# Kernel optimization log

Measured on AMD Instinct MI355X. Metric: run time of the kernel, lower is better.

Reference implementation:

```python
"""One layer of a hybrid decoder trunk (Hymba-style parallel head groups).

Per layer:
  h  = RMSNorm(x)
  [diff-attn q/k/v | retention q/k/v/gate] = h @ W_in   (one combined projection)
  A  = differential attention (4 heads, ALiBi, causal) -> per-head RMSNorm * (1 - lambda_init)
  R  = multi-scale retention (4 heads, chunkwise recurrent, causal) -> per-head RMSNorm * swish(gate)
  x  = x + concat(A, R) @ W_o
  x  = x + CrossAttn(RMSNorm(x), RMSNorm(mem))   (4 heads over 256 memory tokens)
  x  = x + SwiGLU(RMSNorm(x))
out = RMSNorm_final(x)

Inputs: x (BATCH, SEQ, D_MODEL), mem (BATCH, 256, D_MODEL), per-layer weights stacked on a
leading DEPTH axis. Output: (BATCH, SEQ, D_MODEL).
"""
import math
import jax, jax.numpy as jnp
from jax import lax
import numpy as np

D_MODEL = 2048
BATCH = 4
SEQ = 2048
DEPTH = 1

MEM_LEN = 256
DA_HEADS = 4
DA_HEAD_DIM = 128
DA_V_DIM = 2 * DA_HEAD_DIM
RET_HEADS = 4
RET_QK_DIM = 128
RET_V_DIM = 256
MIX_WIDTH = DA_HEADS * DA_V_DIM + RET_HEADS * RET_V_DIM
COL_SIZES = (
    DA_HEADS * 2 * DA_HEAD_DIM,
    DA_HEADS * 2 * DA_HEAD_DIM,
    DA_HEADS * DA_V_DIM,
    RET_HEADS * RET_QK_DIM,
    RET_HEADS * RET_QK_DIM,
    RET_HEADS * RET_V_DIM,
    RET_HEADS * RET_V_DIM,
)
IN_COLS = sum(COL_SIZES)
XATTN_HEADS = 4
XATTN_HEAD_DIM = D_MODEL // XATTN_HEADS
D_FF = ((8 * D_MODEL + 3 * 256 - 1) // (3 * 256)) * 256
BLOCK = 128
CHUNK = 128
NORM_EPS = 1e-6
NEG_INF = -1e30


def rmsnorm(x, g=None, eps=NORM_EPS):
    x32 = x.astype(jnp.float32)
    y = x32 * lax.rsqrt(jnp.mean(x32 * x32, axis=-1, keepdims=True) + eps)
    if g is not None:
        y = y * g.astype(jnp.float32)
    return y.astype(x.dtype)


def alibi_slopes(n_heads):
    return jnp.asarray(2.0 ** (-8.0 * np.arange(1, n_heads + 1) / n_heads), dtype=jnp.float32)


def retention_log_gammas(n_heads):
    return jnp.asarray(np.log(1.0 - 2.0 ** (-5.0 - np.arange(n_heads))), dtype=jnp.float32)


def split_cols(p):
    out, start = [], 0
    for size in COL_SIZES:
        out.append(p[..., start:start + size])
        start += size
    return out


def diff_attention(q, k, v, lam, slopes):
    """q, k: (B,S,H,2,d); v: (B,S,H,2d); causal, ALiBi on both maps. -> (B,S,H,2d)"""
    b, s, h, _, d = q.shape
    nb = s // BLOCK
    scale = d ** -0.5
    qb = q.reshape(b, nb, BLOCK, h, 2, d).transpose(1, 0, 2, 3, 4, 5)
    kpos = jnp.arange(s)
    lam32 = lam.astype(jnp.float32)

    def one_block(args):
        qi, i = args
        qpos = i * BLOCK + jnp.arange(BLOCK)
        sc = jnp.einsum('bqhcd,bkhcd->bhcqk', qi, k).astype(jnp.float32) * scale
        dist = (qpos[:, None] - kpos[None, :]).astype(jnp.float32)
        bias = -slopes[:, None, None, None] * dist
        sc = jnp.where(dist >= 0, sc + bias, NEG_INF)
        p = jax.nn.softmax(sc, axis=-1)
        a = p[:, :, 0] - lam32 * p[:, :, 1]
        return jnp.einsum('bhqk,bkhe->bqhe', a.astype(v.dtype), v)

    out = lax.map(one_block, (qb, jnp.arange(nb)))
    return out.transpose(1, 0, 2, 3, 4).reshape(b, s, h, v.shape[-1])


def retention(q, k, v, log_gamma):
    """Chunkwise-recurrent multi-scale retention. q,k: (B,S,H,dk); v: (B,S,H,dv) -> (B,S,H,dv)"""
    b, s, h, dk = q.shape
    dv = v.shape[-1]
    n = s // CHUNK
    f32 = jnp.float32
    qc = q.astype(f32).reshape(b, n, CHUNK, h, dk).transpose(1, 0, 2, 3, 4)
    kc = (k.astype(f32) * dk ** -0.5).reshape(b, n, CHUNK, h, dk).transpose(1, 0, 2, 3, 4)
    vc = v.astype(f32).reshape(b, n, CHUNK, h, dv).transpose(1, 0, 2, 3, 4)
    idx = jnp.arange(CHUNK, dtype=f32)
    diff = idx[:, None] - idx[None, :]
    intra = jnp.where(diff >= 0, jnp.exp(log_gamma[:, None, None] * jnp.maximum(diff, 0.0)), 0.0)
    q_decay = jnp.exp(log_gamma[None, :] * (idx[:, None] + 1.0))[None, :, :, None]
    k_decay = jnp.exp(log_gamma[None, :] * (CHUNK - 1.0 - idx[:, None]))[None, :, :, None]
    chunk_decay = jnp.exp(log_gamma * CHUNK)[None, :, None, None]

    def step(state, inp):
        qi, ki, vi = inp
        scores = jnp.einsum('bihd,bjhd->bhij', qi, ki) * intra
        inner = jnp.einsum('bhij,bjhe->bihe', scores, vi)
        cross = jnp.einsum('bihd,bhde->bihe', qi, state) * q_decay
        new_state = state * chunk_decay + jnp.einsum('bjhd,bjhe->bhde', ki * k_decay, vi)
        return new_state, inner + cross

    state0 = jnp.zeros((b, h, dk, dv), f32)
    _, out = lax.scan(step, state0, (qc, kc, vc))
    return out.transpose(1, 0, 2, 3, 4).reshape(b, s, h, dv).astype(q.dtype)


def setup_inputs(seed: int = 0) -> dict:
    key = jax.random.key(seed)
    ks = jax.random.split(key, 24)
    f32 = jnp.float32

    def w(k, shape, fan_in):
        return jax.random.normal(k, shape, f32) * fan_in ** -0.5

    def gain(k, shape):
        return 1.0 + 0.02 * jax.random.normal(k, shape, f32)

    return {
        "x": jax.random.normal(ks[0], (BATCH, SEQ, D_MODEL), f32),
        "mem": jax.random.normal(ks[1], (BATCH, MEM_LEN, D_MODEL), f32),
        "norm_mix_g": gain(ks[2], (DEPTH, D_MODEL)),
        "w_in": w(ks[3], (DEPTH, D_MODEL, IN_COLS), D_MODEL),
        "lambda_q1": 0.1 * jax.random.normal(ks[4], (DEPTH, DA_HEAD_DIM), f32),
        "lambda_k1": 0.1 * jax.random.normal(ks[5], (DEPTH, DA_HEAD_DIM), f32),
        "lambda_q2": 0.1 * jax.random.normal(ks[6], (DEPTH, DA_HEAD_DIM), f32),
        "lambda_k2": 0.1 * jax.random.normal(ks[7], (DEPTH, DA_HEAD_DIM), f32),
        "da_subln_g": gain(ks[8], (DEPTH, DA_V_DIM)),
        "w_o": w(ks[9], (DEPTH, MIX_WIDTH, D_MODEL), MIX_WIDTH),
        "norm_x_g": gain(ks[10], (DEPTH, D_MODEL)),
        "norm_mem_g": gain(ks[11], (DEPTH, D_MODEL)),
        "w_xq": w(ks[12], (DEPTH, D_MODEL, D_MODEL), D_MODEL),
        "w_xk": w(ks[13], (DEPTH, D_MODEL, D_MODEL), D_MODEL),
        "w_xv": w(ks[14], (DEPTH, D_MODEL, D_MODEL), D_MODEL),
        "w_xo": w(ks[15], (DEPTH, D_MODEL, D_MODEL), D_MODEL),
        "norm_ffn_g": gain(ks[16], (DEPTH, D_MODEL)),
        "w_gate": w(ks[17], (DEPTH, D_MODEL, D_FF), D_MODEL),
        "w_up": w(ks[18], (DEPTH, D_MODEL, D_FF), D_MODEL),
        "w_down": w(ks[19], (DEPTH, D_FF, D_MODEL), D_FF),
        "norm_f_g": gain(ks[20], (D_MODEL,)),
    }


def reference(x, mem, norm_mix_g, w_in, lambda_q1, lambda_k1, lambda_q2, lambda_k2,
              da_subln_g, w_o, norm_x_g, norm_mem_g, w_xq, w_xk, w_xv, w_xo,
              norm_ffn_g, w_gate, w_up, w_down, norm_f_g):
    b, s, _ = x.shape
    slopes = alibi_slopes(DA_HEADS)
    log_gamma = retention_log_gammas(RET_HEADS)
    for l in range(DEPTH):
        lam_init = 0.8 - 0.6 * math.exp(-0.3 * l)
        h = rmsnorm(x, norm_mix_g[l])
        proj = h @ w_in[l]
        dq, dk, dv, rq, rk, rv, rg = split_cols(proj)
        lam = (jnp.exp(jnp.sum(lambda_q1[l] * lambda_k1[l]))
               - jnp.exp(jnp.sum(lambda_q2[l] * lambda_k2[l])) + lam_init)
        da = diff_attention(dq.reshape(b, s, DA_HEADS, 2, DA_HEAD_DIM),
                            dk.reshape(b, s, DA_HEADS, 2, DA_HEAD_DIM),
                            dv.reshape(b, s, DA_HEADS, DA_V_DIM), lam, slopes)
        da = rmsnorm(da, da_subln_g[l]) * (1.0 - lam_init)
        ret = retention(rq.reshape(b, s, RET_HEADS, RET_QK_DIM),
                        rk.reshape(b, s, RET_HEADS, RET_QK_DIM),
                        rv.reshape(b, s, RET_HEADS, RET_V_DIM), log_gamma)
        ret = rmsnorm(ret).reshape(b, s, RET_HEADS * RET_V_DIM) * jax.nn.silu(rg)
        mixed = jnp.concatenate([da.reshape(b, s, DA_HEADS * DA_V_DIM), ret], axis=-1)
        x = x + mixed @ w_o[l]
        hx = rmsnorm(x, norm_x_g[l])
        hm = rmsnorm(mem, norm_mem_g[l])
        xq = (hx @ w_xq[l]).reshape(b, s, XATTN_HEADS, XATTN_HEAD_DIM)
        xk = (hm @ w_xk[l]).reshape(b, MEM_LEN, XATTN_HEADS, XATTN_HEAD_DIM)
        xv = (hm @ w_xv[l]).reshape(b, MEM_LEN, XATTN_HEADS, XATTN_HEAD_DIM)
        sc = jnp.einsum('bqhd,bkhd->bhqk', xq, xk).astype(jnp.float32) * XATTN_HEAD_DIM ** -0.5
        p = jax.nn.softmax(sc, axis=-1).astype(x.dtype)
        xo = jnp.einsum('bhqk,bkhd->bqhd', p, xv).reshape(b, s, D_MODEL)
        x = x + xo @ w_xo[l]
        hf = rmsnorm(x, norm_ffn_g[l])
        x = x + (jax.nn.silu(hf @ w_gate[l]) * (hf @ w_up[l])) @ w_down[l]
    return rmsnorm(x, norm_f_g)
```

## Files before the change

### kernel.hip

```cpp
#include <hip/hip_runtime.h>
#include <cstdio>
#include <cstdint>
namespace pg8 {
#define PG8_LAS __attribute__((address_space(3)))
typedef unsigned short bf16_t;
typedef short bf16x8 __attribute__((ext_vector_type(8)));
typedef float f32x4 __attribute__((ext_vector_type(4)));
typedef unsigned u32x4 __attribute__((ext_vector_type(4)));
constexpr int BM = 256, BK = 64, HALF = 128, HTB = HALF * BK * 2  , STAGE_BYTES = 8 * HTB, NXCD = 8, WGM = 8;

__host__ __device__ __forceinline__ int lds_byte(int r, int c) { const int st = (r >> 4) * 2 + (c >> 5), rr = r & 15, cc = c & 31, ob = rr * 64 + cc * 2; return st * 1024 + (ob ^ (((ob >> 9) & 1) << 5)); }
__host__ __device__ __forceinline__ void stage_rc(int b, int& R, int& C) { const int st = b / 1024, sb = b % 1024, swz = sb ^ (((sb >> 9) & 1) << 5); R = (st >> 1) * 16 + swz / 64; C = (st & 1) * 32 + (swz % 64) / 2; }
__host__ __device__ __forceinline__ int perm32(int rho) { const int n = rho >> 4, i = rho & 15; return 8 * (i >> 2) + 4 * n + (i & 3); }

struct Unit { int pm, pn; };
struct Gemm { const bf16_t* A; const bf16_t* Bt; int M, N, K; };

struct StaticOrder {
    int nM, nN, nwg, G, c;
    __host__ __device__ void init(int M, int N, int G_, int c_) { nM = M / BM; nN = N / BM; nwg = nM * nN; G = G_; c = c_; }
    __host__ __device__ bool next(int i, Unit& u) const {
        const long L = (long)i * G + c; if (L >= nwg) return false;
        int wgid = (int)L; { const int q = nwg / NXCD, r = nwg % NXCD, xcd = wgid % NXCD, off = wgid / NXCD; wgid = (xcd < r ? xcd * (q + 1) : r * (q + 1) + (xcd - r) * q) + off; }
        const int nig = WGM * nN, gid = wgid / nig, fm = gid * WGM, gsz = (nM - fm) < WGM ? (nM - fm) : WGM;
        u.pm = fm + ((wgid % nig) % gsz); u.pn = (wgid % nig) / gsz; return true;
    }
    __device__ __forceinline__ void a_ready(const Unit&) const {}
    __device__ __forceinline__ void done(const Unit&) const {}
};

__device__ __forceinline__ unsigned cvt_pk_bf16(float lo, float hi) { unsigned r; asm volatile("v_cvt_pk_bf16_f32 %0, %1, %2" : "=v"(r) : "v"(lo), "v"(hi)); return r; }
typedef float f32x2 __attribute__((ext_vector_type(2)));
typedef unsigned u32x2 __attribute__((ext_vector_type(2)));
struct EpiBf16 {
    static constexpr bool PERM = true, AFTER_DRAIN = false;
    bf16_t* O; int ldc;
    __device__ __forceinline__ void operator()(const f32x4 (&acc)[2][2][4][2], const Unit& u, int wr, int wc, int fr, int fq) const {
        const int row0 = u.pm * BM + wr * 64 + fr, col0 = u.pn * BM + wc * 32 + 8 * fq;
#pragma unroll
        for (int ai = 0; ai < 2; ++ai)
#pragma unroll
            for (int m = 0; m < 4; ++m) { bf16_t* rowp = O + (size_t)(row0 + ai * HALF + m * 16) * ldc + col0;
#pragma unroll
                for (int bj = 0; bj < 2; ++bj) { const f32x4 v0 = acc[ai][bj][m][0], v1 = acc[ai][bj][m][1];
                    u32x4 w; w.x = cvt_pk_bf16(v0[0], v0[1]); w.y = cvt_pk_bf16(v0[2], v0[3]); w.z = cvt_pk_bf16(v1[0], v1[1]); w.w = cvt_pk_bf16(v1[2], v1[3]);
                    *(u32x4*)(rowp + bj * HALF) = w; } }
    }
};
struct EpiScaleBf16 {
    static constexpr bool PERM = true, AFTER_DRAIN = false;
    bf16_t* O; int ldc; const float* ssq;
    __device__ __forceinline__ void operator()(const f32x4 (&acc)[2][2][4][2], const Unit& u, int wr, int wc, int fr, int fq) const {
        const int row0 = u.pm * BM + wr * 64 + fr, col0 = u.pn * BM + wc * 32 + 8 * fq;
#pragma unroll
        for (int ai = 0; ai < 2; ++ai)
#pragma unroll
            for (int m = 0; m < 4; ++m) { const int row = row0 + ai * HALF + m * 16; bf16_t* rowp = O + (size_t)row * ldc + col0;
                const float r = 1.0f / sqrtf(ssq[row] * (1.0f / 2048.0f) + 1e-6f);
#pragma unroll
                for (int bj = 0; bj < 2; ++bj) { const f32x4 v0 = acc[ai][bj][m][0] * r, v1 = acc[ai][bj][m][1] * r;
                    u32x4 w; w.x = cvt_pk_bf16(v0[0], v0[1]); w.y = cvt_pk_bf16(v0[2], v0[3]); w.z = cvt_pk_bf16(v1[0], v1[1]); w.w = cvt_pk_bf16(v1[2], v1[3]);
                    *(u32x4*)(rowp + bj * HALF) = w; } }
    }
};
__device__ __forceinline__ float silu_f(float g) { return g * __builtin_amdgcn_rcpf(1.0f + __builtin_amdgcn_exp2f(-1.4426950408889634f * g)); }
struct EpiSwiGLU {
    static constexpr bool PERM = true, AFTER_DRAIN = false;
    bf16_t* O; int ldc; const float* ssq;
    __device__ __forceinline__ void operator()(const f32x4 (&acc)[2][2][4][2], const Unit& u, int wr, int wc, int fr, int fq) const {
        const int row0 = u.pm * BM + wr * 64 + fr, col0 = u.pn * HALF + wc * 32 + 8 * fq;
#pragma unroll
        for (int ai = 0; ai < 2; ++ai)
#pragma unroll
            for (int m = 0; m < 4; ++m) { const int row = row0 + ai * HALF + m * 16; bf16_t* rowp = O + (size_t)row * ldc + col0;
                const float r = 1.0f / sqrtf(ssq[row] * (1.0f / 2048.0f) + 1e-6f);
                float h[8];
#pragma unroll
                for (int n = 0; n < 2; ++n)
#pragma unroll
                    for (int j = 0; j < 4; ++j) { const float g = acc[ai][0][m][n][j] * r, up = acc[ai][1][m][n][j] * r; h[n * 4 + j] = silu_f(g) * up; }
                u32x4 w; w.x = cvt_pk_bf16(h[0], h[1]); w.y = cvt_pk_bf16(h[2], h[3]); w.z = cvt_pk_bf16(h[4], h[5]); w.w = cvt_pk_bf16(h[6], h[7]);
                *(u32x4*)rowp = w; }
    }
};
struct EpiRes {
    static constexpr bool PERM = false, AFTER_DRAIN = false;
    const float* base; float* out; bf16_t* xb; float* ssq; int ldc;
    __device__ __forceinline__ void operator()(const f32x4 (&acc)[2][2][4][2], const Unit& u, int wr, int wc, int fr, int fq) const {
        const int row0 = u.pm * BM + wr * 64 + fr, col0 = u.pn * BM + wc * 32 + 4 * fq;
#pragma unroll
        for (int ai = 0; ai < 2; ++ai)
#pragma unroll
            for (int m = 0; m < 4; ++m) { const int row = row0 + ai * HALF + m * 16; const size_t off = (size_t)row * ldc + col0; float s = 0.f;
#pragma unroll
                for (int bj = 0; bj < 2; ++bj)
#pragma unroll
                    for (int n = 0; n < 2; ++n) { const size_t o2 = off + bj * HALF + n * 16; const f32x4 v = *(const f32x4*)(base + o2) + acc[ai][bj][m][n];
                        *(f32x4*)(out + o2) = v; s += (v[0] * v[0] + v[1] * v[1]) + (v[2] * v[2] + v[3] * v[3]);
                        if (xb) { u32x2 w; w.x = cvt_pk_bf16(v[0], v[1]); w.y = cvt_pk_bf16(v[2], v[3]); *(u32x2*)(xb + o2) = w; } }
                s += __int_as_float(__builtin_amdgcn_ds_swizzle(__float_as_int(s), (16 << 10) | 0x1f)); { auto rr = __builtin_amdgcn_permlane32_swap(__float_as_uint(s), __float_as_uint(s), false, false); s = __uint_as_float(rr[0]) + __uint_as_float(rr[1]); }
                if (fq == 0) atomicAdd(ssq + row, s);
                if (m & 1) asm volatile("" ::: "memory"); }
    }
};
template <class Epi, class Sched, bool ALIGN_EPI = false, bool SP2 = false>
__device__ __forceinline__ void gemm_phase(PG8_LAS unsigned char* lds, const Gemm g, const Sched& S, const Epi& E, const int wave_id) {
    int lane_; asm volatile("v_mbcnt_lo_u32_b32 %0, -1, 0\n\tv_mbcnt_hi_u32_b32 %0, -1, %0" : "=v"(lane_)); const int tid_ = wave_id * 64 + lane_;
    const int tid = tid_, wid = wave_id, lane = tid & 63, wr = wid >> 2, wc = wid & 3, fr = lane & 15, fq = lane >> 4;
    const int K = g.K, nt = K / BK;
    unsigned voffA[2], voffB[2];
#pragma unroll
    for (int i = 0; i < 2; ++i) { int R, C; stage_rc(tid * 16 + i * 8192, R, C); const int Rb = Epi::PERM ? ((R & ~31) + perm32(R & 31)) : R;
        voffA[i] = (unsigned)(R * K + C) * 2u; voffB[i] = (unsigned)(Rb * K + C) * 2u; }
    const size_t kstep = (size_t)(BK * 2);
    const size_t hstep = (size_t)HALF * K * 2;
// ... 136 lines not shown
#define RLX_AGENT __ATOMIC_RELAXED, __HIP_MEMORY_SCOPE_AGENT
#define LDS_WAIT() asm volatile("s_waitcnt lgkmcnt(0)" ::: "memory")
#define VM_WAIT() asm volatile("s_waitcnt vmcnt(0)" ::: "memory")
__device__ __forceinline__ unsigned f2bf(float f) { unsigned u = __builtin_bit_cast(unsigned, f); return (u + 0x7fffu + ((u >> 16) & 1u)) >> 16; }
__device__ __forceinline__ unsigned pk2(float lo, float hi) { return f2bf(lo) | (f2bf(hi) << 16); }
__device__ __forceinline__ float bflo(unsigned w) { return __uint_as_float(w << 16); }
__device__ __forceinline__ float bfhi(unsigned w) { return __uint_as_float(w & 0xffff0000u); }
__device__ __forceinline__ float bf2f(bf16 v) { return __uint_as_float(((unsigned)v) << 16); }

#define XB_TMO      128
#define XB_XCNT(j)  (256  + 64 * (j))
#define XB_XSUB(j)  (1280 + 64 * (j))
#define XB_XGEN(j)  (2304 + 64 * (j))
#define XB_TOP      3328
#define XB_TOPGEN   3392
#define XCD_BAR_WORDS 3456
#define XB_SPIN_CAP (1u << 22)
__device__ __forceinline__ unsigned xb_ld(unsigned* p)              { return __hip_atomic_load(p, __ATOMIC_RELAXED, __HIP_MEMORY_SCOPE_AGENT); }
__device__ __forceinline__ unsigned xb_add(unsigned* p, unsigned v) { return __hip_atomic_fetch_add(p, v, __ATOMIC_RELAXED, __HIP_MEMORY_SCOPE_AGENT); }
__device__ __forceinline__ unsigned xb_xcc_id() { return (unsigned)__builtin_amdgcn_s_getreg((3 << 11) | 20) & 0xFu; }
#define XB_SPIN(cond, bar) do { unsigned _sp = 0; while (cond) { __builtin_amdgcn_s_sleep(1); \
    if ((++_sp & 255u) == 0u) { if (xb_ld(&(bar)[XB_TMO])) break; if (_sp > XB_SPIN_CAP) { atomicAdd(&(bar)[XB_TMO], 1u); break; } } } } while (0)
struct XcdBarrier { unsigned* bar; unsigned x; volatile LAS unsigned* st; };
__device__ __forceinline__ XcdBarrier xcd_barrier_post(unsigned* bar, volatile LAS unsigned* st) {
    XcdBarrier b; b.bar = bar; b.x = xb_xcc_id(); b.st = st;
    if (threadIdx.x == 0) (void)xb_add(&bar[XB_XCNT(b.x)], 1u);
    return b;
}
__device__ __forceinline__ void xcd_barrier_complete(unsigned* bar, unsigned x, unsigned& nloc, unsigned& nx) {
    const unsigned G = gridDim.x * gridDim.y * gridDim.z;
    unsigned sum, cnt, mine, sp = 0u;
    for (;;) {
        sum = 0u; cnt = 0u; mine = 0u;
#pragma unroll
        for (unsigned j = 0; j < 16; ++j) { const unsigned c = xb_ld(&bar[XB_XCNT(j)]); sum += c; cnt += (c > 0u) ? 1u : 0u; mine = (j == x) ? c : mine; }
        if (sum == G) break;
        __builtin_amdgcn_s_sleep(1);
        if ((++sp & 255u) == 0u) { if (xb_ld(&bar[XB_TMO])) break; if (sp > XB_SPIN_CAP) { atomicAdd(&bar[XB_TMO], 1u); break; } }
    }
    nloc = mine > 0u ? mine : 1u; nx = cnt > 0u ? cnt : 1u;
}
__device__ __forceinline__ void xcd_barrier(const XcdBarrier& b) {
    asm volatile("s_waitcnt vmcnt(0)" ::: "memory");
    __syncthreads();
    if (threadIdx.x == 0) {
        unsigned* bar = b.bar;
        __builtin_amdgcn_s_waitcnt(0);
        unsigned nloc = b.st[0], nx = b.st[1];
        if (nloc == 0u) { xcd_barrier_complete(bar, b.x, nloc, nx); b.st[0] = nloc; b.st[1] = nx; }
        const unsigned old = xb_add(&bar[XB_XSUB(b.x)], 1u);
        const unsigned gen = old / nloc;
        if (old + 1u == (gen + 1u) * nloc) {
            __builtin_amdgcn_fence(__ATOMIC_RELEASE, "agent");
            asm volatile("s_waitcnt vmcnt(0)" ::: "memory");
            const unsigned og = xb_add(&bar[XB_TOP], 1u);
            const unsigned tg = og / nx;
            if (og + 1u == (tg + 1u) * nx) xb_add(&bar[XB_TOPGEN], 1u);
            else XB_SPIN(xb_ld(&bar[XB_TOPGEN]) == tg, bar);
            __builtin_amdgcn_fence(__ATOMIC_ACQUIRE, "agent");
            xb_add(&bar[XB_XGEN(b.x)], 1u);
            asm volatile("s_waitcnt vmcnt(0)" ::: "memory");
        } else {
            XB_SPIN(xb_ld(&bar[XB_XGEN(b.x)]) == gen, bar);
            __builtin_amdgcn_fence(__ATOMIC_ACQUIRE, "agent");
            asm volatile("s_waitcnt vmcnt(0)" ::: "memory");
        }
    }
    __syncthreads();
}

__device__ __forceinline__ int lane_id_fresh() { int l; asm volatile("v_mbcnt_lo_u32_b32 %0, -1, 0\n\tv_mbcnt_hi_u32_b32 %0, -1, %0" : "=v"(l)); return l; }
template <int X> __device__ __forceinline__ float swz_xor(float v) { return __int_as_float(__builtin_amdgcn_ds_swizzle(__float_as_int(v), (X << 10) | 0x1f)); }
__device__ __forceinline__ float wave_sum(float v) {
    v += swz_xor<1>(v); v += swz_xor<2>(v); v += swz_xor<4>(v); v += swz_xor<8>(v); v += swz_xor<16>(v);
    auto rr = __builtin_amdgcn_permlane32_swap(__float_as_uint(v), __float_as_uint(v), false, false); return __uint_as_float(rr[0]) + __uint_as_float(rr[1]);
}
__device__ __forceinline__ float wave_max(float v) {
    v = fmaxf(v, swz_xor<1>(v)); v = fmaxf(v, swz_xor<2>(v)); v = fmaxf(v, swz_xor<4>(v)); v = fmaxf(v, swz_xor<8>(v)); v = fmaxf(v, swz_xor<16>(v));
    auto rr = __builtin_amdgcn_permlane32_swap(__float_as_uint(v), __float_as_uint(v), false, false); return fmaxf(__uint_as_float(rr[0]), __uint_as_float(rr[1]));
}

__device__ __forceinline__ void p0_transpose_item(const float* W, int K, int N, bf16* WT, int mode, int row_off, const float* gain, LAS float* scr, int item, int lane) {
    const int nblk = N / 32, kb = item / nblk, nb = item % nblk, k0 = 64 * kb, n0 = 32 * nb;
#pragma unroll 8
    for (int i = 0; i < 32; ++i) { const int kk = 2 * i + (lane >> 5); float w = W[(size_t)(k0 + kk) * N + n0 + (lane & 31)]; if (gain) w *= gain[k0 + kk]; scr[kk * 33 + (lane & 31)] = w; }
    LDS_WAIT(); asm volatile("" ::: "memory");
    const int c = lane & 7;
    const int r0 = (mode == 0) ? (row_off + n0) : (256 * (n0 >> 7) + 128 * (mode - 1) + (n0 & 127));
#pragma unroll
    for (int j = 0; j < 4; ++j) { const int n = (lane >> 3) + 8 * j; const LAS float* s = scr + (8 * c) * 33 + n;
        v4u o; o.x = pk2(s[0 * 33], s[1 * 33]); o.y = pk2(s[2 * 33], s[3 * 33]); o.z = pk2(s[4 * 33], s[5 * 33]); o.w = pk2(s[6 * 33], s[7 * 33]);
        *(v4u*)(WT + (size_t)(r0 + n) * K + k0 + 8 * c) = o; }
    LDS_WAIT(); asm volatile("" ::: "memory");
}
__device__ __forceinline__ void rms_row_to_bf16(const float* xrow, const float* g, bf16* orow, int lane) {
    const f32x4* xr = (const f32x4*)xrow + lane; const f32x4* gr = (const f32x4*)g + lane;
    f32x4 v[8]; float s = 0.f;
#pragma unroll
    for (int j = 0; j < 8; ++j) { v[j] = xr[64 * j]; s += (v[j].x * v[j].x + v[j].y * v[j].y) + (v[j].z * v[j].z + v[j].w * v[j].w); }
    const float r = 1.0f / sqrtf(wave_sum(s) * (1.f / DM) + NORM_EPS);
    v2u* o8 = (v2u*)orow + lane;
#pragma unroll
    for (int j = 0; j < 8; ++j) { const f32x4 gg = gr[64 * j]; v2u w; w.x = pk2(v[j].x * r * gg.x, v[j].y * r * gg.y); w.y = pk2(v[j].z * r * gg.z, v[j].w * r * gg.w); o8[64 * j] = w; }
}

__device__ __forceinline__ float dot_lds_bf16(const LAS float* q, const bf16* k, int n) {
    float s = 0.f;
    for (int d = 0; d < n; d += 8) { const v4u w = *(const v4u*)(k + d);
        s += q[d] * bflo(w.x) + q[d + 1] * bfhi(w.x) + q[d + 2] * bflo(w.y) + q[d + 3] * bfhi(w.y) + q[d + 4] * bflo(w.z) + q[d + 5] * bfhi(w.z) + q[d + 6] * bflo(w.w) + q[d + 7] * bfhi(w.w); }
    return s;
}
__device__ __forceinline__ void naive_da_item(const bf16* P, bf16* MIX, const float* subg, float lam, int b, int h, int i, LAS float* scr, int lane) {
    const size_t rowq = (size_t)(b * SEQ + i) * INC;
    LAS float* qs = scr; LAS float* tmp = scr + 256; LAS float* as = scr + 256 + 2048;
    for (int t = lane; t < 256; t += 64) qs[t] = bf2f(P[rowq + h * 256 + t]);
    LDS_WAIT(); asm volatile("" ::: "memory");
    const float slope = exp2f(-2.0f * (float)(h + 1)), scale = 0.08838834764831845f;
    for (int c = 0; c < 2; ++c) {
        float mx = -3.0e38f;
        for (int j = lane; j <= i; j += 64) {
            const bf16* kr = P + (size_t)(b * SEQ + j) * INC + 1024 + h * 256 + c * 128;
            float s = dot_lds_bf16(qs + c * 128, kr, 128);
            s = s * scale - slope * (float)(i - j);
            tmp[j] = s; mx = fmaxf(mx, s);
        }
        mx = wave_max(mx);
        float sum = 0.f;
        for (int j = lane; j <= i; j += 64) { const float p = __expf(tmp[j] - mx); tmp[j] = p; sum += p; }
        sum = wave_sum(sum);
        const float inv = 1.0f / sum;
        for (int j = lane; j <= i; j += 64) { if (c == 0) as[j] = tmp[j] * inv; else as[j] -= lam * tmp[j] * inv; }
    }
    LDS_WAIT(); asm volatile("" ::: "memory");
    float o0 = 0.f, o1 = 0.f, o2 = 0.f, o3 = 0.f;
    const bf16* vb = P + (size_t)(b * SEQ) * INC + 2048 + h * 256 + 4 * lane;
    for (int j = 0; j <= i; ++j) { const float a = as[j]; const v2u w = *(const v2u*)(vb + (size_t)j * INC);
        o0 += a * bflo(w.x); o1 += a * bfhi(w.x); o2 += a * bflo(w.y); o3 += a * bfhi(w.y); }
    const float ss = wave_sum(o0 * o0 + o1 * o1 + o2 * o2 + o3 * o3);
    const float r = 0.8f / sqrtf(ss * (1.0f / 256.0f) + NORM_EPS);
    const f32x4 g = *(const f32x4*)(subg + 4 * lane);
    v2u w; w.x = pk2(o0 * r * g.x, o1 * r * g.y); w.y = pk2(o2 * r * g.z, o3 * r * g.w);
    *(v2u*)(MIX + (size_t)(b * SEQ + i) * DM + h * 256 + 4 * lane) = w;
    LDS_WAIT(); asm volatile("" ::: "memory");
}
__device__ __forceinline__ void naive_ret_item(const bf16* P, bf16* MIX, int b, int h, int i, LAS float* scr, int lane) {
    const size_t rowq = (size_t)(b * SEQ + i) * INC;
    LAS float* qs = scr; LAS float* as = scr + 256;
    for (int t = lane; t < 128; t += 64) qs[t] = bf2f(P[rowq + 3072 + h * 128 + t]);
    LDS_WAIT(); asm volatile("" ::: "memory");
    const float lg = logf(1.0f - exp2f(-5.0f - (float)h)), scale = 0.08838834764831845f;
    for (int j = lane; j <= i; j += 64) {
        const bf16* kr = P + (size_t)(b * SEQ + j) * INC + 3584 + h * 128;
        const float s = dot_lds_bf16(qs, kr, 128);
        as[j] = s * scale * __expf(lg * (float)(i - j));
    }
    LDS_WAIT(); asm volatile("" ::: "memory");
    float o0 = 0.f, o1 = 0.f, o2 = 0.f, o3 = 0.f;
    const bf16* vb = P + (size_t)(b * SEQ) * INC + 4096 + h * 256 + 4 * lane;
    for (int j = 0; j <= i; ++j) { const float a = as[j]; const v2u w = *(const v2u*)(vb + (size_t)j * INC);
        o0 += a * bflo(w.x); o1 += a * bfhi(w.x); o2 += a * bflo(w.y); o3 += a * bfhi(w.y); }
    const float ss = wave_sum(o0 * o0 + o1 * o1 + o2 * o2 + o3 * o3);
    const float r = 1.0f / sqrtf(ss * (1.0f / 256.0f) + NORM_EPS);
    const v2u gw = *(const v2u*)(P + rowq + 5120 + h * 256 + 4 * lane);
    const float g0 = bflo(gw.x), g1 = bfhi(gw.x), g2 = bflo(gw.y), g3 = bfhi(gw.y);
    v2u w; w.x = pk2(o0 * r * (g0 / (1.0f + __expf(-g0))), o1 * r * (g1 / (1.0f + __expf(-g1)))); w.y = pk2(o2 * r * (g2 / (1.0f + __expf(-g2))), o3 * r * (g3 / (1.0f + __expf(-g3))));
    *(v2u*)(MIX + (size_t)(b * SEQ + i) * DM + 1024 + h * 256 + 4 * lane) = w;
    LDS_WAIT(); asm volatile("" ::: "memory");
}
// ... 204 lines not shown
                    for (int r = 0; r < 16; ++r) { p[r] = __builtin_amdgcn_exp2f(p[r] - mn); ps += p[r]; }
                    l = l * alpha + ps;
                    if (__any(alpha < 1.0f)) {
                        if (hi == 0) al[r32] = alpha;
                        asm volatile("s_waitcnt lgkmcnt(0)" ::: "memory");
#pragma unroll
                        for (int r = 0; r < 16; ++r) { const float a = al[crow(r, hi)];
#pragma unroll
                            for (int d0 = 0; d0 < 8; ++d0) o[d0][r] *= a; }
                    }
                } else {
#pragma unroll
                    for (int r = 0; r < 16; ++r) p[r] = p[r] * 0.08838834764831845f * __builtin_amdgcn_exp2f(tb + slope2 * (float)((r & 3) + 8 * (r >> 2)));
                    if (diag) {
#pragma unroll
                        for (int r = 0; r < 16; ++r) if (k0 + crow(r, hi) > qpos) p[r] = 0.f;
                    }
                }
                bf16x8 pa0, pa1;
                ATT_PK4(p, 0, pa0); ATT_PK4(p, 8, pa1);
#pragma unroll
                for (int d0 = 0; d0 < 8; ++d0) {
#define ATT_VF(ks) ({ const s16x4 lo_ = vtr(Vt + d0 * 512 + (ks) * 8192), hh_ = vtr(Vt + d0 * 512 + (ks) * 8192 + 4096); (bf16x8){lo_[0], lo_[1], lo_[2], lo_[3], hh_[0], hh_[1], hh_[2], hh_[3]}; })
                    const bf16x8 v0 = ATT_VF(2 * hf), v1 = ATT_VF(2 * hf + 1);
#undef ATT_VF
                    o[d0] = __builtin_amdgcn_mfma_f32_32x32x16_bf16(pa0, v0, o[d0], 0, 0, 0);
                    o[d0] = __builtin_amdgcn_mfma_f32_32x32x16_bf16(pa1, v1, o[d0], 0, 0, 0); }
            }
        }
        asm volatile("s_waitcnt vmcnt(0)" ::: "memory"); __syncthreads();
    }
    float sc[16];
    if (MODE == 0) {
        l = halfsum(l);
        float lamv = lam; asm volatile("" : "+v"(lamv));
        if (hi == 0) li[r32] = (comp == 0 ? 1.0f : lamv + 0.2f) / l;
        asm volatile("s_waitcnt lgkmcnt(0)" ::: "memory");
#pragma unroll
        for (int r = 0; r < 16; ++r) sc[r] = li[crow(r, hi)];
        LAS float* EX = (LAS float*)L + (size_t)(w4 * 32) * 256 + r32;
        if (comp == 1) {
#pragma unroll
            for (int r = 0; r < 16; ++r)
#pragma unroll
                for (int d0 = 0; d0 < 8; ++d0) EX[crow(r, hi) * 256 + d0 * 32] = o[d0][r] * sc[r];
        }
        asm volatile("s_waitcnt lgkmcnt(0)" ::: "memory"); __syncthreads();
        if (comp == 0) {
#pragma unroll
            for (int r = 0; r < 16; ++r)
#pragma unroll
                for (int d0 = 0; d0 < 8; ++d0) o[d0][r] = o[d0][r] * sc[r] - EX[crow(r, hi) * 256 + d0 * 32];
        }
    }
    if (MODE == 1 || comp == 0) {
#pragma unroll
        for (int r = 0; r < 16; ++r) { float s = 0.f;
#pragma unroll
            for (int d0 = 0; d0 < 8; ++d0) s += o[d0][r] * o[d0][r];
            s += swz_xor<1>(s); s += swz_xor<2>(s); s += swz_xor<4>(s); s += swz_xor<8>(s); s += swz_xor<16>(s);
            sc[r] = (MODE == 0 ? 0.8f : 1.0f) / sqrtf(s * (1.0f / 256.0f) + NORM_EPS); }
        const size_t orow = (size_t)(b * SEQ + R0);
        if (MODE == 0) {
            float g[8];
#pragma unroll
            for (int d0 = 0; d0 < 8; ++d0) g[d0] = subg[d0 * 32 + r32];
            bf16* Ow = MIX + orow * DM + h * 256 + r32;
#pragma unroll
            for (int r = 0; r < 16; ++r)
#pragma unroll
                for (int d0 = 0; d0 < 8; ++d0) Ow[(size_t)crow(r, hi) * DM + d0 * 32] = (bf16)f2bf(o[d0][r] * sc[r] * g[d0]);
        } else {
            bf16* Ow = MIX + orow * DM + 1024 + h * 256 + r32; const bf16* Gw = PROJ + orow * INC + 5120 + h * 256 + r32;
#pragma unroll
            for (int r = 0; r < 16; ++r)
#pragma unroll
                for (int d0 = 0; d0 < 8; ++d0) { const float gt = bf2f(Gw[(size_t)crow(r, hi) * INC + d0 * 32]);
                    Ow[(size_t)crow(r, hi) * DM + d0 * 32] = (bf16)f2bf(o[d0][r] * sc[r] * (gt * __builtin_amdgcn_rcpf(1.0f + __builtin_amdgcn_exp2f(-LOG2E * gt)))); }
        }
    }
}
__device__ __forceinline__ int p2_class(int k) { const unsigned long long T0 = 0x3d509b2aeb635cfULL, T1 = 0x403110e44994d4ULL; return (int)(((k < 12 ? T0 : T1) >> (5 * (k < 12 ? k : k - 12))) & 31ULL); }
}
struct Args { const float* in[21]; float* out; unsigned char* ws; };
__global__ void __launch_bounds__(NWAVES * 64, 2) mega_fwd(Args args) {
    extern __shared__ __attribute__((aligned(16))) unsigned char lds[];
    LAS unsigned char* L = (LAS unsigned char*)lds;
    volatile LAS unsigned* MISC = (volatile LAS unsigned*)(L + MISC_OFF);
    const int wave = __builtin_amdgcn_readfirstlane((int)threadIdx.x >> 6);
#define MY_LANE() lane_id_fresh()
    const int G = gridDim.x; const int bx = blockIdx.x; const int vcu = (G % 8 == 0) ? (bx % 8) * (G / 8) + bx / 8 : bx;
    unsigned char* ws = args.ws;
    gu32* ctl = (gu32*)(ws + WS_CTL);
    const float* x = args.in[0]; const float* mem = args.in[1];
    float* out = args.out;
    bf16* Win_t = (bf16*)(ws + WS_WIN); bf16* Wo_t = (bf16*)(ws + WS_WO); bf16* Wxq_t = (bf16*)(ws + WS_WXQ); bf16* Wxkv_t = (bf16*)(ws + WS_WXKV);
    bf16* Wxo_t = (bf16*)(ws + WS_WXO); bf16* Wgu_t = (bf16*)(ws + WS_WGU); bf16* Wd_t = (bf16*)(ws + WS_WD);
    bf16* HM = (bf16*)(ws + WS_HM); bf16* XKV = (bf16*)(ws + WS_XKV); bf16* XB = (bf16*)(ws + WS_B); bf16* MIX = (bf16*)(ws + WS_C);
    bf16* PROJ = (bf16*)(ws + WS_A); bf16* XQ = (bf16*)(ws + WS_A); bf16* XO = (bf16*)(ws + WS_A + 32 * MiB); bf16* HFF = (bf16*)(ws + WS_A);
    float* ssq1 = (float*)(ws + WS_SSQ); float* ssq2 = ssq1 + MTOK; float* ssq3 = ssq2 + MTOK;
    for (int u = (int)threadIdx.x; u < (LDS_BYTES - LDSCTL_OFF) / 4; u += NWAVES * 64) ((LAS unsigned*)(L + LDSCTL_OFF))[u] = 0u;
    __syncthreads();
    XcdBarrier bar = xcd_barrier_post((unsigned*)(ctl + CW_BAR), MISC + 8);
    const int gw = vcu * NWAVES + wave, NGW = G * NWAVES;

    {
        LAS float* scr = (LAS float*)(L + RING_OFF + wave * 16384);
        const int lane = MY_LANE(), tid = wave * 64 + lane;
        constexpr int I_IN = (DM / 64) * (INC / 32), I_SQ = (DM / 64) * (DM / 32), I_FF = (DM / 64) * (DFF / 32), I_DN = (DFF / 64) * (DM / 32);
        constexpr int NITEMS = I_IN + 5 * I_SQ + 2 * I_FF + I_DN;
        for (int it = gw; it < NITEMS; it += NGW) {
            int r = it;
            if (r < I_IN) { p0_transpose_item(args.in[3], DM, INC, Win_t, 0, 0, nullptr, scr, r, lane); continue; } r -= I_IN;
            if (r < I_SQ) { p0_transpose_item(args.in[9], DM, DM, Wo_t, 0, 0, nullptr, scr, r, lane); continue; } r -= I_SQ;
            if (r < I_SQ) { p0_transpose_item(args.in[12], DM, DM, Wxq_t, 0, 0, args.in[10], scr, r, lane); continue; } r -= I_SQ;
            if (r < I_SQ) { p0_transpose_item(args.in[13], DM, DM, Wxkv_t, 0, 0, nullptr, scr, r, lane); continue; } r -= I_SQ;
            if (r < I_SQ) { p0_transpose_item(args.in[14], DM, DM, Wxkv_t, 0, DM, nullptr, scr, r, lane); continue; } r -= I_SQ;
            if (r < I_SQ) { p0_transpose_item(args.in[15], DM, DM, Wxo_t, 0, 0, nullptr, scr, r, lane); continue; } r -= I_SQ;
            if (r < I_FF) { p0_transpose_item(args.in[17], DM, DFF, Wgu_t, 1, 0, args.in[16], scr, r, lane); continue; } r -= I_FF;
            if (r < I_FF) { p0_transpose_item(args.in[18], DM, DFF, Wgu_t, 2, 0, args.in[16], scr, r, lane); continue; } r -= I_FF;
            p0_transpose_item(args.in[19], DFF, DM, Wd_t, 0, 0, nullptr, scr, r, lane);
        }
        for (int m = gw; m < MTOK; m += NGW) rms_row_to_bf16(x + (size_t)m * DM, args.in[2], XB + (size_t)m * DM, lane);
        for (int m = gw; m < MMEM; m += NGW) rms_row_to_bf16(mem + (size_t)m * DM, args.in[11], HM + (size_t)m * DM, lane);
        for (int i = bx * (NWAVES * 64) + tid; i < 3 * MTOK; i += G * NWAVES * 64) ssq1[i] = 0.f;
    }
    xcd_barrier(bar);

    {
        pg8::Gemm g{XB, Win_t, MTOK, INC, DM}; pg8::StaticOrder S; S.init(MTOK, INC, G, bx);
        pg8::EpiBf16 E{PROJ, INC};
        pg8::gemm_phase<pg8::EpiBf16, pg8::StaticOrder, true, true>(L + RING_OFF, g, S, E, wave);
    }
    {
        pg8::Gemm g{HM, Wxkv_t, MMEM, 2 * DM, DM}; pg8::StaticOrder S; S.init(MMEM, 2 * DM, G, bx);
        pg8::EpiBf16 E{XKV, 2 * DM};
        pg8::gemm_phase<pg8::EpiBf16, pg8::StaticOrder, true, true>(L + RING_OFF, g, S, E, wave);
    }
    xcd_barrier(bar);

    {
        float lam;
        { int l2 = MY_LANE(); asm volatile("" : "+v"(l2));
          const float a1 = args.in[4][l2] * args.in[5][l2] + args.in[4][l2 + 64] * args.in[5][l2 + 64];
          const float a2 = args.in[6][l2] * args.in[7][l2] + args.in[6][l2 + 64] * args.in[7][l2 + 64];
          lam = __uint_as_float(__builtin_amdgcn_readfirstlane(__float_as_uint(__expf(wave_sum(a1)) - __expf(wave_sum(a2))))); }
        for (;;) {
            __syncthreads();
            unsigned qa = MISC_OFF; asm volatile("" : "+v"(qa));
            if (wave == 0 && MY_LANE() == 0) *(volatile LAS unsigned*)(L + qa) = __hip_atomic_fetch_add((unsigned*)(ctl + CW_Q), 1u, __ATOMIC_RELAXED, __HIP_MEMORY_SCOPE_AGENT);
            __syncthreads();
            const int u = __builtin_amdgcn_readfirstlane((int)*(volatile LAS unsigned*)(L + qa));
            if (u >= 384) break;
            const int cls = att::p2_class(u >> 4), bh = u & 15;
            if (cls < 16) att::causal_unit<0>(L, PROJ, MIX, args.in[8], lam, bh >> 2, bh & 3, cls, wave);
            else att::causal_unit<1>(L, PROJ, MIX, nullptr, 0.f, bh >> 2, bh & 3, cls - 16, wave);
        }
    }
    xcd_barrier(bar);

    {
        pg8::Gemm g{MIX, Wo_t, MTOK, DM, DM}; pg8::StaticOrder S; S.init(MTOK, DM, G, bx);
        pg8::EpiRes E{x, out, XB, ssq1, DM};
        pg8::gemm_phase<pg8::EpiRes, pg8::StaticOrder, true, true>(L + RING_OFF, g, S, E, wave);
    }
    xcd_barrier(bar);

    {
        pg8::Gemm g{XB, Wxq_t, MTOK, DM, DM}; pg8::StaticOrder S; S.init(MTOK, DM, G, bx);
        pg8::EpiScaleBf16 E{XQ, DM, ssq1};
        pg8::gemm_phase<pg8::EpiScaleBf16, pg8::StaticOrder, true, true>(L + RING_OFF, g, S, E, wave);
    }
    xcd_barrier(bar);

    {
        if ((vcu & 1) == 0) { const int u = vcu >> 1, bh = u >> 3; att::xattn_unit(L, XQ, XKV, XO, bh >> 2, bh & 3, u & 7, wave); }
    }
    xcd_barrier(bar);

    {
        pg8::Gemm g{XO, Wxo_t, MTOK, DM, DM}; pg8::StaticOrder S; S.init(MTOK, DM, G, bx);
        pg8::EpiRes E{out, out, XB, ssq2, DM};
        pg8::gemm_phase<pg8::EpiRes, pg8::StaticOrder, true, true>(L + RING_OFF, g, S, E, wave);
    }
    xcd_barrier(bar);

    {
        pg8::Gemm g{XB, Wgu_t, MTOK, 2 * DFF, DM}; pg8::StaticOrder S; S.init(MTOK, 2 * DFF, G, bx);
        pg8::EpiSwiGLU E{HFF, DFF, ssq2};
        pg8::gemm_phase<pg8::EpiSwiGLU, pg8::StaticOrder, true, true>(L + RING_OFF, g, S, E, wave);
    }
    xcd_barrier(bar);

    {
        pg8::Gemm g{HFF, Wd_t, MTOK, DM, DFF}; pg8::StaticOrder S; S.init(MTOK, DM, G, bx);
        pg8::EpiRes E{out, out, nullptr, ssq3, DM};
        pg8::gemm_phase<pg8::EpiRes, pg8::StaticOrder, true, true>(L + RING_OFF, g, S, E, wave);
    }
    xcd_barrier(bar);

    int lane9 = MY_LANE(); asm volatile("" : "+v"(lane9));
    for (int m = gw; m < MTOK; m += NGW) {
        const float r = 1.0f / sqrtf(ssq3[m] * (1.0f / DM) + NORM_EPS);
        f32x4* xr = (f32x4*)(out + (size_t)m * DM) + lane9; const f32x4* gr = (const f32x4*)args.in[20] + lane9;
#pragma unroll
        for (int j = 0; j < 8; ++j) { const f32x4 v = xr[64 * j]; const f32x4 gg = gr[64 * j]; xr[64 * j] = v * r * gg; }
    }
}

extern "C" void kernel_launch(void* const* d_in, const int* in_sizes, int n_in, void* d_out, int out_size, void* d_ws, size_t ws_size, hipStream_t stream) {
    static int grid = 0;
    if (grid == 0) {
        if (n_in != 21 || in_sizes[0] != MTOK * DM || out_size != MTOK * DM || ws_size < WS_END) { fprintf(stderr, "kernel_launch: unexpected shapes / workspace (n_in %d, ws %zu)\n", n_in, ws_size); grid = -1; return; }
        int dev = 0, cus = 0, per_cu = 0;
        if (hipGetDevice(&dev) != hipSuccess || hipDeviceGetAttribute(&cus, hipDeviceAttributeMultiprocessorCount, dev) != hipSuccess) { grid = -1; return; }
        if (hipFuncSetAttribute((const void*)mega_fwd, hipFuncAttributeMaxDynamicSharedMemorySize, LDS_BYTES) != hipSuccess) { fprintf(stderr, "kernel_launch: hipFuncSetAttribute failed\n"); grid = -1; return; }
        if (hipOccupancyMaxActiveBlocksPerMultiprocessor(&per_cu, (const void*)mega_fwd, NWAVES * 64, LDS_BYTES) != hipSuccess || per_cu < 1) { fprintf(stderr, "kernel_launch: occupancy query reports %d blocks per CU\n", per_cu); (void)hipGetLastError(); grid = -1; return; }
        grid = cus;
    }
    if (grid < 0) return;
    if (hipMemsetAsync((char*)d_ws + WS_CTL, 0, CTL_ZERO_BYTES, stream) != hipSuccess) return;
    Args a{};
    for (int i = 0; i < 21; ++i) a.in[i] = (const float*)d_in[i];
    a.out = (float*)d_out; a.ws = (unsigned char*)d_ws;
    hipLaunchKernelGGL(mega_fwd, dim3(grid), dim3(NWAVES * 64), LDS_BYTES, stream, a);
}
```

Before: 1.327 ms.

## Defer FFN weight transposes into idle phases and fold mem KV GEMM into attention queue

Moves the FFN gate/up weight transposes into the cross-attention phase, run by the half of the CUs that were idle there. The down-projection transpose moves to CUs with index 128 and up, after the SwiGLU GEMM. The memory K/V projection GEMM becomes 64 single-tile work items pulled from the dynamic attention queue, removing a separate GEMM pass. The transpose loader now batches all 32 global loads into registers before writing LDS, raising memory-level parallelism at the cost of registers. It also adds PROBE_* repeat macros (default 1) for timing experiments; the split relies on grid size assumptions such as G/2 and bx>=128.

After: 1.177 ms. 1.13x faster.

```diff
diff --git a/kernel.hip b/kernel.hip
--- a/kernel.hip
+++ b/kernel.hip
@@ -31,6 +31,11 @@
 
 __device__ __forceinline__ unsigned cvt_pk_bf16(float lo, float hi) { unsigned r; asm volatile("v_cvt_pk_bf16_f32 %0, %1, %2" : "=v"(r) : "v"(lo), "v"(hi)); return r; }
 typedef float f32x2 __attribute__((ext_vector_type(2)));
+struct OneUnit { int pm, pn;
+    __device__ __forceinline__ bool next(int i, Unit& u) const { if (i != 0) return false; u.pm = pm; u.pn = pn; return true; }
+    __device__ __forceinline__ void a_ready(const Unit&) const {}
+    __device__ __forceinline__ void done(const Unit&) const {}
+};
 typedef unsigned u32x2 __attribute__((ext_vector_type(2)));
 struct EpiBf16 {
     static constexpr bool PERM = true, AFTER_DRAIN = false;
@@ -333,8 +338,16 @@
 
 __device__ __forceinline__ void p0_transpose_item(const float* W, int K, int N, bf16* WT, int mode, int row_off, const float* gain, LAS float* scr, int item, int lane) {
     const int nblk = N / 32, kb = item / nblk, nb = item % nblk, k0 = 64 * kb, n0 = 32 * nb;
-#pragma unroll 8
-    for (int i = 0; i < 32; ++i) { const int kk = 2 * i + (lane >> 5); float w = W[(size_t)(k0 + kk) * N + n0 + (lane & 31)]; if (gain) w *= gain[k0 + kk]; scr[kk * 33 + (lane & 31)] = w; }
+    float wv[32];
+    const float* Wp = W + (size_t)(k0 + (lane >> 5)) * N + n0 + (lane & 31);
+#pragma unroll
+    for (int i = 0; i < 32; ++i) wv[i] = Wp[(size_t)(2 * i) * N];
+    if (gain) {
+#pragma unroll
+        for (int i = 0; i < 32; ++i) wv[i] *= gain[k0 + 2 * i + (lane >> 5)];
+    }
+#pragma unroll
+    for (int i = 0; i < 32; ++i) scr[(2 * i + (lane >> 5)) * 33 + (lane & 31)] = wv[i];
     LDS_WAIT(); asm volatile("" ::: "memory");
     const int c = lane & 7;
     const int r0 = (mode == 0) ? (row_off + n0) : (256 * (n0 >> 7) + 128 * (mode - 1) + (n0 & 127));
@@ -705,6 +718,21 @@
 }
 __device__ __forceinline__ int p2_class(int k) { const unsigned long long T0 = 0x3d509b2aeb635cfULL, T1 = 0x403110e44994d4ULL; return (int)(((k < 12 ? T0 : T1) >> (5 * (k < 12 ? k : k - 12))) & 31ULL); }
 }
+#ifndef PROBE_P0
+#define PROBE_P0 1
+#endif
+#ifndef PROBE_P2
+#define PROBE_P2 1
+#endif
+#ifndef PROBE_P4
+#define PROBE_P4 1
+#endif
+#ifndef PROBE_P5
+#define PROBE_P5 1
+#endif
+#ifndef PROBE_P7
+#define PROBE_P7 1
+#endif
 struct Args { const float* in[21]; float* out; unsigned char* ws; };
 __global__ void __launch_bounds__(NWAVES * 64, 2) mega_fwd(Args args) {
     extern __shared__ __attribute__((aligned(16))) unsigned char lds[];
@@ -727,11 +755,11 @@
     XcdBarrier bar = xcd_barrier_post((unsigned*)(ctl + CW_BAR), MISC + 8);
     const int gw = vcu * NWAVES + wave, NGW = G * NWAVES;
 
-    {
+    for (int rep_ = 0; rep_ < PROBE_P0; ++rep_) {
         LAS float* scr = (LAS float*)(L + RING_OFF + wave * 16384);
         const int lane = MY_LANE(), tid = wave * 64 + lane;
         constexpr int I_IN = (DM / 64) * (INC / 32), I_SQ = (DM / 64) * (DM / 32), I_FF = (DM / 64) * (DFF / 32), I_DN = (DFF / 64) * (DM / 32);
-        constexpr int NITEMS = I_IN + 5 * I_SQ + 2 * I_FF + I_DN;
+        constexpr int NITEMS = I_IN + 5 * I_SQ;
         for (int it = gw; it < NITEMS; it += NGW) {
             int r = it;
             if (r < I_IN) { p0_transpose_item(args.in[3], DM, INC, Win_t, 0, 0, nullptr, scr, r, lane); continue; } r -= I_IN;
@@ -739,10 +767,7 @@
             if (r < I_SQ) { p0_transpose_item(args.in[12], DM, DM, Wxq_t, 0, 0, args.in[10], scr, r, lane); continue; } r -= I_SQ;
             if (r < I_SQ) { p0_transpose_item(args.in[13], DM, DM, Wxkv_t, 0, 0, nullptr, scr, r, lane); continue; } r -= I_SQ;
             if (r < I_SQ) { p0_transpose_item(args.in[14], DM, DM, Wxkv_t, 0, DM, nullptr, scr, r, lane); continue; } r -= I_SQ;
-            if (r < I_SQ) { p0_transpose_item(args.in[15], DM, DM, Wxo_t, 0, 0, nullptr, scr, r, lane); continue; } r -= I_SQ;
-            if (r < I_FF) { p0_transpose_item(args.in[17], DM, DFF, Wgu_t, 1, 0, args.in[16], scr, r, lane); continue; } r -= I_FF;
-            if (r < I_FF) { p0_transpose_item(args.in[18], DM, DFF, Wgu_t, 2, 0, args.in[16], scr, r, lane); continue; } r -= I_FF;
-            p0_transpose_item(args.in[19], DFF, DM, Wd_t, 0, 0, nullptr, scr, r, lane);
+            p0_transpose_item(args.in[15], DM, DM, Wxo_t, 0, 0, nullptr, scr, r, lane);
         }
         for (int m = gw; m < MTOK; m += NGW) rms_row_to_bf16(x + (size_t)m * DM, args.in[2], XB + (size_t)m * DM, lane);
         for (int m = gw; m < MMEM; m += NGW) rms_row_to_bf16(mem + (size_t)m * DM, args.in[11], HM + (size_t)m * DM, lane);
@@ -753,11 +778,6 @@
     {
         pg8::Gemm g{XB, Win_t, MTOK, INC, DM}; pg8::StaticOrder S; S.init(MTOK, INC, G, bx);
         pg8::EpiBf16 E{PROJ, INC};
-        pg8::gemm_phase<pg8::EpiBf16, pg8::StaticOrder, true, true>(L + RING_OFF, g, S, E, wave);
-    }
-    {
-        pg8::Gemm g{HM, Wxkv_t, MMEM, 2 * DM, DM}; pg8::StaticOrder S; S.init(MMEM, 2 * DM, G, bx);
-        pg8::EpiBf16 E{XKV, 2 * DM};
         pg8::gemm_phase<pg8::EpiBf16, pg8::StaticOrder, true, true>(L + RING_OFF, g, S, E, wave);
     }
     xcd_barrier(bar);
@@ -768,13 +788,21 @@
           const float a1 = args.in[4][l2] * args.in[5][l2] + args.in[4][l2 + 64] * args.in[5][l2 + 64];
           const float a2 = args.in[6][l2] * args.in[7][l2] + args.in[6][l2 + 64] * args.in[7][l2 + 64];
           lam = __uint_as_float(__builtin_amdgcn_readfirstlane(__float_as_uint(__expf(wave_sum(a1)) - __expf(wave_sum(a2))))); }
+        for (int rep_ = 0; rep_ < PROBE_P2; ++rep_)
         for (;;) {
             __syncthreads();
             unsigned qa = MISC_OFF; asm volatile("" : "+v"(qa));
-            if (wave == 0 && MY_LANE() == 0) *(volatile LAS unsigned*)(L + qa) = __hip_atomic_fetch_add((unsigned*)(ctl + CW_Q), 1u, __ATOMIC_RELAXED, __HIP_MEMORY_SCOPE_AGENT);
+            if (wave == 0 && MY_LANE() == 0) *(volatile LAS unsigned*)(L + qa) = __hip_atomic_fetch_add((unsigned*)(ctl + CW_Q + 64 * rep_), 1u, __ATOMIC_RELAXED, __HIP_MEMORY_SCOPE_AGENT);
             __syncthreads();
-            const int u = __builtin_amdgcn_readfirstlane((int)*(volatile LAS unsigned*)(L + qa));
-            if (u >= 384) break;
+            const int u0 = __builtin_amdgcn_readfirstlane((int)*(volatile LAS unsigned*)(L + qa));
+            if (u0 >= 64 + 384) break;
+            if (u0 < 64) {
+                pg8::Gemm g{HM, Wxkv_t, MMEM, 2 * DM, DM}; pg8::OneUnit S{u0 & 3, u0 >> 2};
+                pg8::EpiBf16 E{XKV, 2 * DM};
+                pg8::gemm_phase<pg8::EpiBf16, pg8::OneUnit, true, true>(L + RING_OFF, g, S, E, wave);
+                continue;
+            }
+            const int u = u0 - 64;
             const int cls = att::p2_class(u >> 4), bh = u & 15;
             if (cls < 16) att::causal_unit<0>(L, PROJ, MIX, args.in[8], lam, bh >> 2, bh & 3, cls, wave);
             else att::causal_unit<1>(L, PROJ, MIX, nullptr, 0.f, bh >> 2, bh & 3, cls - 16, wave);
@@ -789,7 +817,7 @@
     }
     xcd_barrier(bar);
 
-    {
+    for (int rep_ = 0; rep_ < PROBE_P4; ++rep_) {
         pg8::Gemm g{XB, Wxq_t, MTOK, DM, DM}; pg8::StaticOrder S; S.init(MTOK, DM, G, bx);
         pg8::EpiScaleBf16 E{XQ, DM, ssq1};
         pg8::gemm_phase<pg8::EpiScaleBf16, pg8::StaticOrder, true, true>(L + RING_OFF, g, S, E, wave);
@@ -797,7 +825,16 @@
     xcd_barrier(bar);
 
     {
+        for (int rep_ = 0; rep_ < PROBE_P5; ++rep_)
         if ((vcu & 1) == 0) { const int u = vcu >> 1, bh = u >> 3; att::xattn_unit(L, XQ, XKV, XO, bh >> 2, bh & 3, u & 7, wave); }
+        else {
+            LAS float* scr = (LAS float*)(L + RING_OFF + wave * 16384); const int lane = MY_LANE();
+            constexpr int I_FF = (DM / 64) * (DFF / 32);
+            for (int it = (vcu >> 1) * NWAVES + wave; it < 2 * I_FF; it += (G / 2) * NWAVES) {
+                if (it < I_FF) p0_transpose_item(args.in[17], DM, DFF, Wgu_t, 1, 0, args.in[16], scr, it, lane);
+                else p0_transpose_item(args.in[18], DM, DFF, Wgu_t, 2, 0, args.in[16], scr, it - I_FF, lane);
+            }
+        }
     }
     xcd_barrier(bar);
 
@@ -808,10 +845,15 @@
     }
     xcd_barrier(bar);
 
-    {
+    for (int rep_ = 0; rep_ < PROBE_P7; ++rep_) {
         pg8::Gemm g{XB, Wgu_t, MTOK, 2 * DFF, DM}; pg8::StaticOrder S; S.init(MTOK, 2 * DFF, G, bx);
         pg8::EpiSwiGLU E{HFF, DFF, ssq2};
         pg8::gemm_phase<pg8::EpiSwiGLU, pg8::StaticOrder, true, true>(L + RING_OFF, g, S, E, wave);
+        if (rep_ == 0 && bx >= 128) {
+            LAS float* scr = (LAS float*)(L + RING_OFF + wave * 16384); const int lane = MY_LANE();
+            constexpr int I_DN = (DFF / 64) * (DM / 32);
+            for (int it = (bx - 128) * NWAVES + wave; it < I_DN; it += 128 * NWAVES) p0_transpose_item(args.in[19], DFF, DM, Wd_t, 0, 0, nullptr, scr, it, lane);
+        }
     }
     xcd_barrier(bar);
 
```
